# Performance work log

Hardware: AMD Instinct MI355X
Metric: run time of the kernel (lower is better)

The kernel has to match this reference:

```python
"""Hybrid decoder block: parallel gated differential-attention and gated-linear-attention branches.

Inputs: x (BATCH, SEQ, D_MODEL) float32 plus learned parameters (per-layer tensors stacked on a
leading DEPTH axis). Sixteen learned meta tokens are prepended (positions 0..15), the layer stack
runs over SEQ+16 positions causally, a final RMSNorm is applied and the meta positions are dropped.
Output: (BATCH, SEQ, D_MODEL).
"""
import math
import jax, jax.numpy as jnp
from jax import lax
import numpy as np

D_MODEL = 1024
BATCH = 4
SEQ = 4096
DEPTH = 1

N_META = 16
ROPE_THETA = 500000.0
NORM_EPS = 1e-5

DA_HEADS = 8
DA_HEAD_DIM = 64
DA_V_DIM = 2 * DA_HEAD_DIM
DA_QK_WIDTH = DA_HEADS * 2 * DA_HEAD_DIM
DA_WIDTH = DA_HEADS * DA_V_DIM
DA_ROT_DIM = DA_HEAD_DIM // 4
Q_BLOCK = 128

GLA_HEADS = 4
GLA_KEY_DIM = D_MODEL // 2
GLA_VAL_DIM = D_MODEL
GLA_DK = GLA_KEY_DIM // GLA_HEADS
GLA_DV = GLA_VAL_DIM // GLA_HEADS
GLA_GATE_RANK = 16
GLA_GATE_NORMALIZER = 16.0
GLA_CHUNK = 64

IN_SPLITS = (DA_QK_WIDTH, DA_QK_WIDTH, DA_WIDTH, DA_WIDTH,
             GLA_KEY_DIM, GLA_KEY_DIM, GLA_VAL_DIM, GLA_VAL_DIM,
             GLA_GATE_RANK,
             D_MODEL, D_MODEL)
W_IN_COLS = 4 * 1024 + 512 + 512 + 1024 + 1024 + 16 + 2 * 1024


def rms_norm(x, w, eps=NORM_EPS):
    xf = x.astype(jnp.float32)
    y = xf * lax.rsqrt(jnp.mean(xf * xf, axis=-1, keepdims=True) + eps)
    return (y * w.astype(jnp.float32)).astype(x.dtype)


def partial_rope(x, pos):
    half = DA_ROT_DIM // 2
    inv_freq = ROPE_THETA ** (-jnp.arange(half, dtype=jnp.float32) / half)
    ang = pos.astype(jnp.float32)[:, None] * inv_freq[None, :]
    cos, sin = jnp.cos(ang), jnp.sin(ang)
    xr = x[..., :DA_ROT_DIM].astype(jnp.float32)
    x1, x2 = xr[..., :half], xr[..., half:]
    rot = jnp.concatenate([x1 * cos - x2 * sin, x2 * cos + x1 * sin], axis=-1).astype(x.dtype)
    return jnp.concatenate([rot, x[..., DA_ROT_DIM:]], axis=-1)


def diff_attn_block(q1, q2, q_pos, k1, k2, v, k_pos, lam):
    scale = DA_HEAD_DIM ** -0.5
    mask = k_pos[None, :] <= q_pos[:, None]

    def probs(q, k):
        s = jnp.einsum("bhqd,bhkd->bhqk", q, k).astype(jnp.float32) * scale
        return jax.nn.softmax(jnp.where(mask, s, -jnp.inf), axis=-1)

    p = probs(q1, k1) - lam * probs(q2, k2)
    return jnp.einsum("bhqk,bhkv->bhqv", p.astype(v.dtype), v)


def diff_attention(q1, q2, k1, k2, v, pos, lam):
    B, H, L, d = q1.shape
    S = L - N_META
    nb = S // Q_BLOCK
    o_meta = diff_attn_block(q1[:, :, :N_META], q2[:, :, :N_META], pos[:N_META],
                             k1[:, :, :N_META], k2[:, :, :N_META], v[:, :, :N_META],
                             pos[:N_META], lam)

    def blocks(t):
        return t[:, :, N_META:].reshape(B, H, nb, Q_BLOCK, t.shape[-1]).transpose(2, 0, 1, 3, 4)

    pos_b = pos[N_META:].reshape(nb, Q_BLOCK)
    o_real = lax.map(lambda a: diff_attn_block(a[0], a[1], a[2], k1, k2, v, pos, lam),
                     (blocks(q1), blocks(q2), pos_b))
    o_real = o_real.transpose(1, 2, 0, 3, 4).reshape(B, H, S, v.shape[-1])
    return jnp.concatenate([o_meta, o_real], axis=2)


def gla_chunk(state, q, k, v, lg):
    f32 = jnp.float32
    C = q.shape[2]
    qf = q.astype(f32) * (GLA_DK ** -0.5)
    kf, vf = k.astype(f32), v.astype(f32)
    b = jnp.cumsum(lg.astype(f32), axis=2)
    causal = jnp.tril(jnp.ones((C, C), dtype=bool))[None, None, :, :, None]
    decay = jnp.exp(jnp.where(causal, b[:, :, :, None, :] - b[:, :, None, :, :], -jnp.inf))
    a = jnp.einsum("bhtc,bhjc,bhtjc->bhtj", qf, kf, decay)
    o = (jnp.einsum("bhtj,bhjv->bhtv", a, vf)
         + jnp.einsum("bhtc,bhcv->bhtv", qf * jnp.exp(b), state))
    b_last = b[:, :, -1]
    new_state = (jnp.exp(b_last)[..., None] * state
                 + jnp.einsum("bhjc,bhjv->bhcv", kf * jnp.exp(b_last[:, :, None, :] - b), vf))
    return new_state, o.astype(v.dtype)


def gla(q, k, v, lg):
    B, H, L, _ = q.shape
    S = L - N_META
    nc = S // GLA_CHUNK
    s0 = jnp.zeros((B, H, GLA_DK, GLA_DV), jnp.float32)
    s1, o_meta = gla_chunk(s0, q[:, :, :N_META], k[:, :, :N_META], v[:, :, :N_META], lg[:, :, :N_META])

    def chunks(t):
        return t[:, :, N_META:].reshape(B, H, nc, GLA_CHUNK, t.shape[-1]).transpose(2, 0, 1, 3, 4)

    _, o_real = lax.scan(lambda st, xs: gla_chunk(st, *xs), s1,
                         (chunks(q), chunks(k), chunks(v), chunks(lg)))
    o_real = o_real.transpose(1, 2, 0, 3, 4).reshape(B, H, S, GLA_DV)
    return jnp.concatenate([o_meta, o_real], axis=2)


def hybrid_layer(h, pos, lam_init, norm_w, w_in, lam_q1, lam_k1, lam_q2, lam_k2, da_subln_w,
                 gla_gate_w2, gla_gate_b, gla_norm_w, w_branch_a, w_branch_b, w_out):
    B, L, _ = h.shape
    u = rms_norm(h, norm_w)
    proj = u @ w_in
    (a_q, a_k, a_v, a_z, g_q, g_k, g_v, g_z, g_lr, gate_a, gate_b) = jnp.split(
        proj, list(np.cumsum(IN_SPLITS)[:-1]), axis=-1)

    qa = a_q.reshape(B, L, DA_HEADS, 2, DA_HEAD_DIM).transpose(3, 0, 2, 1, 4)
    ka = a_k.reshape(B, L, DA_HEADS, 2, DA_HEAD_DIM).transpose(3, 0, 2, 1, 4)
    va = a_v.reshape(B, L, DA_HEADS, DA_V_DIM).transpose(0, 2, 1, 3)
    q1, q2 = partial_rope(qa[0], pos), partial_rope(qa[1], pos)
    k1, k2 = partial_rope(ka[0], pos), partial_rope(ka[1], pos)
    lam = (jnp.exp(jnp.sum(lam_q1.astype(jnp.float32) * lam_k1.astype(jnp.float32)))
           - jnp.exp(jnp.sum(lam_q2.astype(jnp.float32) * lam_k2.astype(jnp.float32)))
           + lam_init)
    o_a = diff_attention(q1, q2, k1, k2, va, pos, lam)
    o_a = rms_norm(o_a, da_subln_w) * (1.0 - lam_init)
    o_a = o_a.transpose(0, 2, 1, 3).reshape(B, L, DA_WIDTH) * jax.nn.silu(a_z)
    y_a = o_a @ w_branch_a

    qb = g_q.reshape(B, L, GLA_HEADS, GLA_DK).transpose(0, 2, 1, 3)
    kb = g_k.reshape(B, L, GLA_HEADS, GLA_DK).transpose(0, 2, 1, 3)
    vb = g_v.reshape(B, L, GLA_HEADS, GLA_DV).transpose(0, 2, 1, 3)
    gk = (g_lr @ gla_gate_w2 + gla_gate_b).astype(jnp.float32)
    lg = (jax.nn.log_sigmoid(gk) / GLA_GATE_NORMALIZER).reshape(B, L, GLA_HEADS, GLA_DK).transpose(0, 2, 1, 3)
    o_b = rms_norm(gla(qb, kb, vb, lg), gla_norm_w)
    o_b = o_b.transpose(0, 2, 1, 3).reshape(B, L, GLA_VAL_DIM) * jax.nn.silu(g_z)
    y_b = o_b @ w_branch_b

    merged = jax.nn.sigmoid(gate_a) * y_a + jax.nn.sigmoid(gate_b) * y_b
    return h + merged @ w_out


def setup_inputs(seed: int = 0) -> dict:
    key = jax.random.key(seed)
    ks = jax.random.split(key, 17)
    f32 = jnp.float32
    n = lambda k, shape, s: jax.random.normal(k, shape, f32) * s
    return {
        "x": n(ks[0], (BATCH, SEQ, D_MODEL), 1.0),
        "meta_tokens": n(ks[1], (N_META, D_MODEL), 1.0),
        "norm_w": 1.0 + n(ks[2], (DEPTH, D_MODEL), 0.02),
        "w_in": n(ks[3], (DEPTH, D_MODEL, W_IN_COLS), D_MODEL ** -0.5),
        "lam_q1": n(ks[4], (DEPTH, DA_HEAD_DIM), 0.1),
        "lam_k1": n(ks[5], (DEPTH, DA_HEAD_DIM), 0.1),
        "lam_q2": n(ks[6], (DEPTH, DA_HEAD_DIM), 0.1),
        "lam_k2": n(ks[7], (DEPTH, DA_HEAD_DIM), 0.1),
        "da_subln_w": 1.0 + n(ks[8], (DEPTH, DA_V_DIM), 0.02),
        "gla_gate_w2": n(ks[9], (DEPTH, GLA_GATE_RANK, GLA_KEY_DIM), GLA_GATE_RANK ** -0.5),
        "gla_gate_b": n(ks[10], (DEPTH, GLA_KEY_DIM), 0.01),
        "gla_norm_w": 1.0 + n(ks[11], (DEPTH, GLA_DV), 0.02),
        "w_branch_a": n(ks[12], (DEPTH, DA_WIDTH, D_MODEL), DA_WIDTH ** -0.5),
        "w_branch_b": n(ks[13], (DEPTH, GLA_VAL_DIM, D_MODEL), GLA_VAL_DIM ** -0.5),
        "w_out": n(ks[14], (DEPTH, D_MODEL, D_MODEL), D_MODEL ** -0.5),
        "final_norm_w": 1.0 + n(ks[15], (D_MODEL,), 0.02),
    }


def reference(x, meta_tokens, norm_w, w_in, lam_q1, lam_k1, lam_q2, lam_k2, da_subln_w,
              gla_gate_w2, gla_gate_b, gla_norm_w, w_branch_a, w_branch_b, w_out, final_norm_w):
    B, S, D = x.shape
    meta = jnp.broadcast_to(meta_tokens.astype(x.dtype)[None], (B, N_META, D))
    h = jnp.concatenate([meta, x], axis=1)
    pos = jnp.arange(N_META + S, dtype=jnp.int32)
    for layer in range(DEPTH):
        lam_init = 0.8 - 0.6 * math.exp(-0.3 * layer)
        h = hybrid_layer(h, pos, lam_init, norm_w[layer], w_in[layer], lam_q1[layer], lam_k1[layer],
                         lam_q2[layer], lam_k2[layer], da_subln_w[layer], gla_gate_w2[layer],
                         gla_gate_b[layer], gla_norm_w[layer], w_branch_a[layer], w_branch_b[layer],
                         w_out[layer])
    return rms_norm(h, final_norm_w)[:, N_META:]
```

## Files before the change

### kernel.hip

```cpp
#include <hip/hip_runtime.h>
#include <hip/hip_cooperative_groups.h>
#include <cstdio>
#include <cstdint>
namespace cg = cooperative_groups;

#ifndef MULTI_LAUNCH
#define MULTI_LAUNCH 0
#endif
#ifndef PROBE_REP
#define PROBE_REP 0
#endif

typedef unsigned short bf16_t;
typedef short bf16x8 __attribute__((ext_vector_type(8)));
typedef float f32x4 __attribute__((ext_vector_type(4)));
typedef float f32x2 __attribute__((ext_vector_type(2)));
typedef float f32x16 __attribute__((ext_vector_type(16)));
typedef unsigned u32x4 __attribute__((ext_vector_type(4)));
typedef unsigned u32x2 __attribute__((ext_vector_type(2)));
typedef __bf16 bfv2 __attribute__((ext_vector_type(2)));

#define DI __device__ __forceinline__
#define MFMA32(a, b, c) __builtin_amdgcn_mfma_f32_32x32x16_bf16((a), (b), (c), 0, 0, 0)
#define MFMA16(a, b, c) __builtin_amdgcn_mfma_f32_16x16x32_bf16((a), (b), (c), 0, 0, 0)
// ... 702 lines not shown
        unsigned char* sK_ = lds + (buf_) * A_STAGE; unsigned char* sV_ = sK_ + A_KB;                                         \
        _Pragma("unroll") for (int i = 0; i < 2; ++i) { const int pi = tid + 512 * i, row = pi >> 4, c = pi & 15;              \
            *(u32x4*)(sK_ + row * A_KROWB + c * 16) = KR[i]; }                                                                \
        _Pragma("unroll") for (int i = 0; i < 2; ++i) { const int pi = tid + 512 * i, dv = pi >> 3, c = pi & 7;                \
            unsigned char* d_ = sV_ + dv * A_VROWB + (c >> 1) * 32 + 8 * (c & 1); u32x2 a_, b_; a_.x = VR[i].x; a_.y = VR[i].y; b_.x = VR[i].z; b_.y = VR[i].w; \
            *(u32x2*)d_ = a_; *(u32x2*)(d_ + 16) = b_; }                                                                      \
    }
    {
        const bf16_t* km_ = akm + (size_t)krow_ * 1024 + hd * 128 + kc_ * 8;
        k0r[0] = *(const u32x4*)km_; k0r[1] = *(const u32x4*)(km_ + 32 * 1024);
        const bf16_t* vm_ = avTm + (size_t)(hd * 128 + vdv_) * 64 + vc_ * 8;
        v0r[0] = *(const u32x4*)vm_; v0r[1] = *(const u32x4*)(vm_ + 64 * 64);
    }
    A_STORE(k0r, v0r, 0);
    __syncthreads();
    for (int tt = 0; tt < T; ++tt) {
        if (tt + 1 < T) A_LOAD_REAL(k0r, v0r);
        attn_tile(lds + (tt & 1) * A_STAGE, lds + (tt & 1) * A_STAGE + A_KB, tt, qb, qs, sub, l31, h, qf, O, m, l);
        if (tt + 1 < T) A_STORE(k0r, v0r, (tt + 1) & 1);
        __syncthreads();
    }
#undef A_LOAD_REAL
#undef A_STORE
    float lam;
    {
        const float a_ = wave_sum(p.lq1[lane] * p.lk1[lane]);
        const float b_ = wave_sum(p.lq2[lane] * p.lk2[lane]);
        lam = expf(a_) - expf(b_) + 0.2f;
    }
    const float ltot = l + __shfl_xor(l, 32);
    const float linv = 1.0f / ltot;
    float* ex = (float*)lds;
    if (sub == 1) {
#pragma unroll
        for (int d = 0; d < 4; ++d)
#pragma unroll
            for (int i = 0; i < 16; ++i) { ex[(rt * 32 + l31) * 129 + d * 32 + (i & 3) + 8 * (i >> 2) + 4 * h] = O[d][i] * linv; if (i == 15) __builtin_amdgcn_sched_barrier(0); }
    }
    __syncthreads();
    if (sub == 0) {
        float ss = 0.f;
#pragma unroll
        for (int d = 0; d < 4; ++d)
#pragma unroll
            for (int i = 0; i < 16; ++i) {
                const float o2 = ex[(rt * 32 + l31) * 129 + d * 32 + (i & 3) + 8 * (i >> 2) + 4 * h];
                const float o = O[d][i] * linv - lam * o2;
                O[d][i] = o; ss += o * o;
                if (i == 15) __builtin_amdgcn_sched_barrier(0);
            }
        ss += __shfl_xor(ss, 32);
        const float rstd = 1.0f / sqrtf(ss * (1.0f / 128.0f) + EPS);
#pragma unroll
        for (int d = 0; d < 4; ++d)
#pragma unroll
            for (int g = 0; g < 4; ++g) {
                bf16_t* zp = az + grow * 1024 + hd * 128 + d * 32 + 8 * g + 4 * h;
                const u32x2 zz = *(const u32x2*)zp;
                u32x2 o;
                o.x = pk2(O[d][4 * g] * rstd * siluf_(bflo(zz.x)), O[d][4 * g + 1] * rstd * siluf_(bfhi(zz.x)));
                o.y = pk2(O[d][4 * g + 2] * rstd * siluf_(bflo(zz.y)), O[d][4 * g + 3] * rstd * siluf_(bfhi(zz.y)));
                *(u32x2*)zp = o;
                if (g == 3) __builtin_amdgcn_sched_barrier(0);
            }
    }
    __syncthreads();
}

constexpr int L_KROWB = 272, L_VROWB = 144, L_SROWB = 272;
constexpr int GLA_DL = 4;
#define L_BAR() { asm volatile("s_waitcnt lgkmcnt(0)" ::: "memory"); __builtin_amdgcn_s_barrier(); asm volatile("" ::: "memory"); }
template <int DL>
DI void gla_item(const Params& p, unsigned char* lds, int b, int hh, int sl) {
    constexpr int SLW = 32 * DL, NVP = SLW / 64;
    constexpr int L_K = 0, L_V = 64 * L_KROWB, L_S = L_V + SLW * L_VROWB;
    const int tid = opaque_tid(), lane = tid & 63, wave = tid >> 6, l15 = lane & 15, g = lane >> 4;
    const int tt = wave & 3, dvt = wave >> 2;
    unsigned char* ws = p.ws;
    unsigned char* dout = (unsigned char*)p.out;
    const bf16_t* gq = (const bf16_t*)(dout + DO_GQ);
    const bf16_t* gk = (const bf16_t*)(dout + DO_GK);
    const bf16_t* gvT = (const bf16_t*)(ws + OFF_GVT);
    const bf16_t* ktt = (const bf16_t*)(ws + OFF_WIN_T);
    const float* dec = (const float*)(ws + OFF_DEC);
    bf16_t* gz = (bf16_t*)(ws + OFF_GZ);
    float* ssqb = (float*)(ws + OFF_SSQB);
    unsigned char* sK = lds + L_K; unsigned char* sV = lds + L_V; unsigned char* sS = lds + L_S;
    for (int i = tid; i < SLW * L_SROWB / 4; i += 512) ((unsigned*)sS)[i] = 0u;
    f32x4 sacc[DL][2];
#pragma unroll
    for (int dl = 0; dl < DL; ++dl)
#pragma unroll
        for (int c = 0; c < 2; ++c) sacc[dl][c] = (f32x4){0.f, 0.f, 0.f, 0.f};
    u32x4 nk[2]; u32x4 nv[NVP]; bf16x8 nq[4]; bf16x8 nkt[2][2]; float nd[2]; u32x2 ngz[DL];
    const int cc0 = 16 * (2 * tt) + l15;
    const int dv0 = 16 * (dvt * DL);
    const int krow_ = tid >> 4, kc_ = tid & 15, vdv_ = tid >> 3, vc_ = tid & 7;
    const bf16_t* kp = gk + ((size_t)b * 4096 + krow_) * 512 + hh * 128 + kc_ * 8;
    const bf16_t* vp_ = gvT + ((size_t)(b * 4 + hh) * 256 + sl * SLW + vdv_) * 4096 + vc_ * 8;
    const bf16_t* ktp = ktt + ((size_t)(b * 4 + hh) * 128 + cc0) * 4096 + 8 * g;
    const float* dp = dec + (size_t)b * 64 * 512 + hh * 128 + cc0;
    const bf16_t* qp = gq + ((size_t)b * 4096 + 16 * tt + l15) * 512 + hh * 128 + 8 * g;
    bf16_t* gzp = gz + ((size_t)b * 4096 + 16 * tt + l15) * 1024 + hh * 256 + sl * SLW + dv0 + 4 * g;
#define L_LOAD_META()                                                                                                         \
    {                                                                                                                         \
        const bf16_t* km_ = (const bf16_t*)(ws + OFF_KTM) + (size_t)krow_ * 512 + hh * 128 + kc_ * 8;                         \
        nk[0] = *(const u32x4*)km_; nk[1] = *(const u32x4*)(km_ + 32 * 512);                                                  \
        _Pragma("unroll") for (int i = 0; i < NVP; ++i)                                                                       \
            nv[i] = *(const u32x4*)((const bf16_t*)(ws + OFF_GVTM) + (size_t)(hh * 256 + sl * SLW + vdv_ + 64 * i) * 64 + vc_ * 8); \
        _Pragma("unroll") for (int ct = 0; ct < 2; ++ct) _Pragma("unroll") for (int ks = 0; ks < 2; ++ks)                     \
            nkt[ct][ks] = *(const bf16x8*)((const bf16_t*)(ws + OFF_KTTM) + (size_t)(hh * 128 + cc0 + 16 * ct) * 64 + 32 * ks + 8 * g); \
        _Pragma("unroll") for (int ct = 0; ct < 2; ++ct) nd[ct] = ((const float*)(ws + OFF_DECM))[hh * 128 + cc0 + 16 * ct];  \
        _Pragma("unroll") for (int ks = 0; ks < 4; ++ks) nq[ks] = (bf16x8){0, 0, 0, 0, 0, 0, 0, 0};                           \
        _Pragma("unroll") for (int dl = 0; dl < DL; ++dl) ngz[dl] = (u32x2){0u, 0u};                                          \
    }
#define L_LOAD_REAL()                                                                                                         \
    {                                                                                                                         \
        nk[0] = *(const u32x4*)kp; nk[1] = *(const u32x4*)(kp + 32 * 512); kp += 64 * 512;                                    \
        _Pragma("unroll") for (int i = 0; i < NVP; ++i) nv[i] = *(const u32x4*)(vp_ + (size_t)(64 * i) * 4096);               \
        vp_ += 64;                                                                                                            \
        _Pragma("unroll") for (int ct = 0; ct < 2; ++ct) _Pragma("unroll") for (int ks = 0; ks < 2; ++ks)                     \
            nkt[ct][ks] = *(const bf16x8*)(ktp + (size_t)(16 * ct) * 4096 + 32 * ks);                                         \
        ktp += 64;                                                                                                            \
        nd[0] = dp[0]; nd[1] = dp[16]; dp += 512;                                                                             \
        _Pragma("unroll") for (int ks = 0; ks < 4; ++ks) nq[ks] = *(const bf16x8*)(qp + 32 * ks);                             \
        qp += 64 * 512;                                                                                                       \
        _Pragma("unroll") for (int dl = 0; dl < DL; ++dl) ngz[dl] = *(const u32x2*)(gzp + 16 * dl);                           \
        gzp += 64 * 1024;                                                                                                     \
    }
#define L_STORE()                                                                                                             \
    {                                                                                                                         \
        _Pragma("unroll") for (int i = 0; i < 2; ++i) { const int pi = tid + 512 * i, row = pi >> 4, c = pi & 15;              \
            *(u32x4*)(sK + row * L_KROWB + c * 16) = nk[i]; }                                                                 \
        _Pragma("unroll") for (int i = 0; i < NVP; ++i) *(u32x4*)(sV + (vdv_ + 64 * i) * L_VROWB + vc_ * 16) = nv[i];          \
    }
    L_LOAD_META();
    L_STORE();
    for (int n = 0; n <= 64; ++n) {
        bf16x8 cq[4], ckt[2][2]; float cd[2]; u32x2 cgz[DL];
#pragma unroll
        for (int ks = 0; ks < 4; ++ks) cq[ks] = nq[ks];
#pragma unroll
        for (int ct = 0; ct < 2; ++ct) { cd[ct] = nd[ct]; ckt[ct][0] = nkt[ct][0]; ckt[ct][1] = nkt[ct][1]; }
#pragma unroll
        for (int dl = 0; dl < DL; ++dl) cgz[dl] = ngz[dl];
        L_BAR();
        if (n + 1 <= 64) L_LOAD_REAL();
        if (n > 0) {
            f32x4 at[4];
#pragma unroll
            for (int jt = 0; jt < 4; ++jt) at[jt] = (f32x4){0.f, 0.f, 0.f, 0.f};
#pragma unroll
            for (int jt = 0; jt < 4; ++jt)
#pragma unroll
                for (int ks = 0; ks < 4; ++ks) {
                    const bf16x8 kf = *(const bf16x8*)(sK + (jt * 16 + l15) * L_KROWB + (ks * 32 + 8 * g) * 2);
                    at[jt] = MFMA16(kf, cq[ks], at[jt]);
                }
            const int tl = 16 * tt + l15;
#pragma unroll
            for (int jt = 0; jt < 4; ++jt)
#pragma unroll
                for (int i = 0; i < 4; ++i) if (16 * jt + 4 * g + i > tl) at[jt][i] = 0.f;
            bf16x8 pa[2];
#pragma unroll
            for (int s2 = 0; s2 < 2; ++s2) {
                u32x4 t;
                t.x = pk2(at[2 * s2][0], at[2 * s2][1]); t.y = pk2(at[2 * s2][2], at[2 * s2][3]);
                t.z = pk2(at[2 * s2 + 1][0], at[2 * s2 + 1][1]); t.w = pk2(at[2 * s2 + 1][2], at[2 * s2 + 1][3]);
                pa[s2] = __builtin_bit_cast(bf16x8, t);
            }
            const size_t row = (size_t)b * 4096 + (n - 1) * 64 + 16 * tt + l15;
#pragma unroll
            for (int dl = 0; dl < DL; ++dl) {
                const int dvr = dv0 + 16 * dl + l15;
                f32x4 o = (f32x4){0.f, 0.f, 0.f, 0.f};
#pragma unroll
                for (int s2 = 0; s2 < 2; ++s2) {
                    const unsigned char* vp = sV + dvr * L_VROWB + (32 * s2 + 4 * g) * 2;
                    const u32x2 lo = *(const u32x2*)vp, hi = *(const u32x2*)(vp + 32);
                    u32x4 vv; vv.x = lo.x; vv.y = lo.y; vv.z = hi.x; vv.w = hi.y;
                    o = MFMA16(__builtin_bit_cast(bf16x8, vv), pa[s2], o);
                }
#pragma unroll
                for (int ks = 0; ks < 4; ++ks) {
                    const bf16x8 sf = *(const bf16x8*)(sS + dvr * L_SROWB + (ks * 32 + 8 * g) * 2);
                    o = MFMA16(sf, cq[ks], o);
                }
                float ss = (o[0] * o[0] + o[1] * o[1]) + (o[2] * o[2] + o[3] * o[3]);
                ss += __shfl_xor(ss, 16); ss += __shfl_xor(ss, 32);
                u32x2 ov;
                ov.x = pk2(o[0] * siluf_(bflo(cgz[dl].x)), o[1] * siluf_(bfhi(cgz[dl].x)));
                ov.y = pk2(o[2] * siluf_(bflo(cgz[dl].y)), o[3] * siluf_(bfhi(cgz[dl].y)));
                *(u32x2*)(gz + row * 1024 + hh * 256 + sl * SLW + dv0 + 16 * dl + 4 * g) = ov;
                if (g == 0) ssqb[(row * 4 + hh) * 16 + sl * 2 * DL + dvt * DL + dl] = ss;
            }
        }
#pragma unroll
        for (int dl = 0; dl < DL; ++dl) {
#pragma unroll
            for (int ks = 0; ks < 2; ++ks) {
                const bf16x8 vf = *(const bf16x8*)(sV + (dv0 + 16 * dl + l15) * L_VROWB + (32 * ks + 8 * g) * 2);
                sacc[dl][0] = MFMA16(vf, ckt[0][ks], sacc[dl][0]);
                sacc[dl][1] = MFMA16(vf, ckt[1][ks], sacc[dl][1]);
            }
#pragma unroll
            for (int ct = 0; ct < 2; ++ct)
#pragma unroll
                for (int i = 0; i < 4; ++i) sacc[dl][ct][i] *= cd[ct];
        }
        L_BAR();
#pragma unroll
        for (int dl = 0; dl < DL; ++dl)
#pragma unroll
            for (int ct = 0; ct < 2; ++ct)
#pragma unroll
                for (int i = 0; i < 4; ++i)
                    *(bf16_t*)(sS + (dv0 + 16 * dl + 4 * g + i) * L_SROWB + (cc0 + 16 * ct) * 2) = f2bf(sacc[dl][ct][i]);
        if (n + 1 <= 64) L_STORE();
    }
#undef L_LOAD_META
#undef L_LOAD_REAL
#undef L_STORE
    __syncthreads();
}

DI void phase2(const Params& p, unsigned char* lds) {
    const int tid = opaque_tid();
    volatile unsigned* sItem = (volatile unsigned*)(lds + LDS_ITEM);
    constexpr unsigned NSL = 8 / GLA_DL, N_GLA = 2 * NSL, N_ATT = 128;
    if (tid == 0) sItem[1] = 0u;
    for (;;) {
        if (tid == 0) {
            unsigned* heads = (unsigned*)(p.ws + OFF_CTR);
            const unsigned x0 = (unsigned)__builtin_amdgcn_s_getreg((3 << 11) | 20) & 7u;
            unsigned k = sItem[1], it = 0xffffffffu;
            while (k < 8u) {
                const unsigned x = (x0 + k) & 7u;
                const unsigned got = atomicAdd(heads + x, 1u);
                if (got < N_GLA + N_ATT) { it = got | (x << 16); break; }
                ++k;
            }
            sItem[1] = k; sItem[0] = it;
        }
        __syncthreads();
        const unsigned item = (unsigned)__builtin_amdgcn_readfirstlane((int)sItem[0]);
        __syncthreads();
        if (item == 0xffffffffu) break;
        const unsigned x = item >> 16, idx = item & 0xffffu;
        if (idx < N_GLA) { const unsigned gi = x * N_GLA + idx; gla_item<GLA_DL>(p, lds, gi / (4 * NSL), (gi / NSL) & 3, gi % NSL); }
        else { const unsigned a = idx - N_GLA, pair = 4 * x + (a >> 5); attn_item(p, lds, pair & 3, pair >> 2, 31 - (int)(a & 31)); }
    }
}

DI void phase25(const Params& p, unsigned char* lds) {
    const int tid = opaque_tid(), lane = tid & 63, wave = tid >> 6;
    const float* ssqb = (const float*)(p.ws + OFF_SSQB);
    bf16_t* gz = (bf16_t*)(p.ws + OFF_GZ);
    for (int it = blockIdx.x; it < MROWS / 8; it += gridDim.x) {
        const size_t row = (size_t)it * 8 + wave;
        float s = ssqb[(row * 4 + (lane >> 4)) * 16 + (lane & 15)];
        s += __shfl_xor(s, 1); s += __shfl_xor(s, 2); s += __shfl_xor(s, 4); s += __shfl_xor(s, 8);
        const float r = 1.0f / sqrtf(s * (1.0f / 256.0f) + EPS);
        u32x4* ptr = (u32x4*)(gz + row * 1024 + lane * 16);
#pragma unroll
        for (int j = 0; j < 2; ++j) {
            u32x4 u = ptr[j], o;
            o.x = pk2(bflo(u.x) * r, bfhi(u.x) * r); o.y = pk2(bflo(u.y) * r, bfhi(u.y) * r);
            o.z = pk2(bflo(u.z) * r, bfhi(u.z) * r); o.w = pk2(bflo(u.w) * r, bfhi(u.w) * r);
            ptr[j] = o;
        }
    }
}

template <int PASS>
struct EpiMerge {
    static constexpr bool PERM = false, AFTER_DRAIN = false;
    unsigned char* ws;
    DI void operator()(const pg8::f32x4 (&acc)[2][2][4][2], const pg8::Unit& u, int wr, int wc, int fr, int fq) const {
        const unsigned char* sg = ws + (PASS == 0 ? OFF_SGB : OFF_SGA);
        bf16_t* merged = (bf16_t*)(ws + OFF_AK);
#pragma unroll
        for (int ai = 0; ai < 2; ++ai)
#pragma unroll
            for (int m = 0; m < 4; ++m) {
                const size_t tok = (size_t)u.pm * 256 + ai * 128 + wr * 64 + m * 16 + fr;
#pragma unroll
                for (int bj = 0; bj < 2; ++bj)
#pragma unroll
                    for (int n = 0; n < 2; ++n) {
                        const size_t off = tok * 1024 + u.pn * 256 + bj * 128 + wc * 32 + n * 16 + 4 * fq;
                        const unsigned ug = *(const unsigned*)(sg + off);
                        const float q = 1.0f / 255.0f;
                        float m0 = (float)(ug & 255u) * q * acc[ai][bj][m][n][0], m1 = (float)((ug >> 8) & 255u) * q * acc[ai][bj][m][n][1];
                        float m2 = (float)((ug >> 16) & 255u) * q * acc[ai][bj][m][n][2], m3 = (float)(ug >> 24) * q * acc[ai][bj][m][n][3];
                        if (PASS == 1) { const u32x2 t = *(const u32x2*)(merged + off); m0 += bflo(t.x); m1 += bfhi(t.x); m2 += bflo(t.y); m3 += bfhi(t.y); }
                        u32x2 o; o.x = pk2(m0, m1); o.y = pk2(m2, m3);
                        *(u32x2*)(merged + off) = o;
                    }
            }
    }
};
struct EpiOut {
    static constexpr bool PERM = false, AFTER_DRAIN = false;
    unsigned char* ws; const float* x; float* out;
    DI void operator()(const pg8::f32x4 (&acc)[2][2][4][2], const pg8::Unit& u, int wr, int wc, int fr, int fq) const {
        float* ssqh = (float*)(ws + OFF_SSQH);
#pragma unroll
        for (int ai = 0; ai < 2; ++ai)
#pragma unroll
            for (int m = 0; m < 4; ++m) {
                const size_t tok = (size_t)u.pm * 256 + ai * 128 + wr * 64 + m * 16 + fr;
                float ss = 0.f;
#pragma unroll
                for (int bj = 0; bj < 2; ++bj)
#pragma unroll
                    for (int n = 0; n < 2; ++n) {
                        const size_t off = tok * 1024 + u.pn * 256 + bj * 128 + wc * 32 + n * 16 + 4 * fq;
                        const f32x4 xv = *(const f32x4*)(x + off);
                        f32x4 o;
                        o.x = xv.x + acc[ai][bj][m][n][0]; o.y = xv.y + acc[ai][bj][m][n][1];
                        o.z = xv.z + acc[ai][bj][m][n][2]; o.w = xv.w + acc[ai][bj][m][n][3];
                        ss += (o.x * o.x + o.y * o.y) + (o.z * o.z + o.w * o.w);
                        *(f32x4*)(out + off) = o;
                    }
                ss += __shfl_xor(ss, 16); ss += __shfl_xor(ss, 32);
                if (fq == 0) ssqh[tok * 16 + u.pn * 4 + wc] = ss;
            }
    }
};
DI void phase3(const Params& p, unsigned char* lds) {
    SchedSq S;
    {
        pg8::Gemm g; g.A = (const bf16_t*)(p.ws + OFF_GZ); g.Bt = (const bf16_t*)(p.ws + OFF_WB_T); g.M = MROWS; g.N = 1024; g.K = 1024;
        EpiMerge<0> E; E.ws = p.ws;
        pg8::gemm_phase<EpiMerge<0>, SchedSq, true, true>((PG8_LAS unsigned char*)lds, g, S, E);
    }
    {
        pg8::Gemm g; g.A = (const bf16_t*)(p.ws + OFF_AZ); g.Bt = (const bf16_t*)(p.ws + OFF_WA_T); g.M = MROWS; g.N = 1024; g.K = 1024;
        EpiMerge<1> E; E.ws = p.ws;
        pg8::gemm_phase<EpiMerge<1>, SchedSq, true, true>((PG8_LAS unsigned char*)lds, g, S, E);
    }
}
DI void phase4(const Params& p, unsigned char* lds) {
    SchedSq S;
    pg8::Gemm g; g.A = (const bf16_t*)(p.ws + OFF_AK); g.Bt = (const bf16_t*)(p.ws + OFF_WO_T); g.M = MROWS; g.N = 1024; g.K = 1024;
    EpiOut E; E.ws = p.ws; E.x = p.x; E.out = p.out;
    pg8::gemm_phase<EpiOut, SchedSq, true, true>((PG8_LAS unsigned char*)lds, g, S, E);
}

DI void phase5(const Params& p, unsigned char* lds) {
    const int tid = opaque_tid(), lane = tid & 63, wave = tid >> 6;
    const float* ssqh = (const float*)(p.ws + OFF_SSQH);
    for (int it = blockIdx.x; it < MROWS / 8; it += gridDim.x) {
        const size_t row = (size_t)it * 8 + wave;
        float s = lane < 16 ? ssqh[row * 16 + lane] : 0.f;
        s = wave_sum(s);
        const float rstd = 1.0f / sqrtf(s * (1.0f / 1024.0f) + EPS);
        f32x4* orow = (f32x4*)(p.out + row * 1024) + lane;
        const f32x4* wrow = (const f32x4*)p.final_w + lane;
#pragma unroll
        for (int j = 0; j < 4; ++j) {
            f32x4 v = orow[64 * j]; const f32x4 w = wrow[64 * j];
            v.x = v.x * rstd * w.x; v.y = v.y * rstd * w.y; v.z = v.z * rstd * w.z; v.w = v.w * rstd * w.w;
            orow[64 * j] = v;
        }
    }
}

#define XB_TMO      128
#define XB_XCNT(j)  (256  + 64 * (j))
#define XB_XSUB(j)  (1280 + 64 * (j))
#define XB_XGEN(j)  (2304 + 64 * (j))
#define XB_TOP      3328
#define XB_TOPGEN   3392
#define XCD_BAR_WORDS 3456
#define XB_SPIN_CAP (1u << 18)
#define LAS __attribute__((address_space(3)))
DI unsigned xb_ld(unsigned* p)              { return __hip_atomic_load(p, __ATOMIC_RELAXED, __HIP_MEMORY_SCOPE_AGENT); }
DI unsigned xb_add(unsigned* p, unsigned v) { return __hip_atomic_fetch_add(p, v, __ATOMIC_RELAXED, __HIP_MEMORY_SCOPE_AGENT); }
DI unsigned xb_xcc_id() { return (unsigned)__builtin_amdgcn_s_getreg((3 << 11) | 20) & 0xFu; }
#define XB_SPIN(cond, bar) do { unsigned _sp = 0; while (cond) { __builtin_amdgcn_s_sleep(1); \
    if ((++_sp & 255u) == 0u) { if (xb_ld(&(bar)[XB_TMO])) break; if (_sp > XB_SPIN_CAP) { atomicAdd(&(bar)[XB_TMO], 1u); break; } } } } while (0)
struct XcdBarrier { unsigned* bar; unsigned x; volatile LAS unsigned* st; };
DI XcdBarrier xcd_barrier_post(unsigned* bar, volatile LAS unsigned* st) {
    XcdBarrier b; b.bar = bar; b.x = xb_xcc_id(); b.st = st;
    if (threadIdx.x == 0) (void)xb_add(&bar[XB_XCNT(b.x)], 1u);
    return b;
}
DI void xcd_barrier_complete(unsigned* bar, unsigned x, unsigned& nloc, unsigned& nx) {
    const unsigned G = gridDim.x * gridDim.y * gridDim.z;
    unsigned sum, cnt, mine, sp = 0u;
    for (;;) {
        sum = 0u; cnt = 0u; mine = 0u;
#pragma unroll
        for (unsigned j = 0; j < 16; ++j) { const unsigned c = xb_ld(&bar[XB_XCNT(j)]); sum += c; cnt += (c > 0u) ? 1u : 0u; mine = (j == x) ? c : mine; }
        if (sum == G) break;
        __builtin_amdgcn_s_sleep(1);
        if ((++sp & 255u) == 0u) { if (xb_ld(&bar[XB_TMO])) break; if (sp > XB_SPIN_CAP) { atomicAdd(&bar[XB_TMO], 1u); break; } }
    }
    nloc = mine > 0u ? mine : 1u; nx = cnt > 0u ? cnt : 1u;
}
DI void xcd_barrier(const XcdBarrier& b) {
    asm volatile("s_waitcnt vmcnt(0)" ::: "memory");
    __syncthreads();
    if (threadIdx.x == 0) {
        unsigned* bar = b.bar;
        __builtin_amdgcn_s_waitcnt(0);
        unsigned nloc = b.st[0], nx = b.st[1];
        if (nloc == 0u) { xcd_barrier_complete(bar, b.x, nloc, nx); b.st[0] = nloc; b.st[1] = nx; }
        const unsigned old = xb_add(&bar[XB_XSUB(b.x)], 1u);
        const unsigned gen = old / nloc;
        if (old + 1u == (gen + 1u) * nloc) {
            __builtin_amdgcn_fence(__ATOMIC_RELEASE, "agent");
            asm volatile("s_waitcnt vmcnt(0)" ::: "memory");
            const unsigned og = xb_add(&bar[XB_TOP], 1u);
            const unsigned tg = og / nx;
            if (og + 1u == (tg + 1u) * nx) xb_add(&bar[XB_TOPGEN], 1u);
            else XB_SPIN(xb_ld(&bar[XB_TOPGEN]) == tg, bar);
            __builtin_amdgcn_fence(__ATOMIC_ACQUIRE, "agent");
            xb_add(&bar[XB_XGEN(b.x)], 1u);
            asm volatile("s_waitcnt vmcnt(0)" ::: "memory");
        } else {
            XB_SPIN(xb_ld(&bar[XB_XGEN(b.x)]) == gen, bar);
            __builtin_amdgcn_fence(__ATOMIC_ACQUIRE, "agent");
            asm volatile("s_waitcnt vmcnt(0)" ::: "memory");
        }
    }
    __syncthreads();
}

DI void run_phase(const Params& p, unsigned char* lds, int ph) {
    switch (ph) {
        case 0: phase0(p, lds); break;
        case 1: phase1(p, lds); break;
        case 2: phase15(p, lds); break;
        case 3: phase2(p, lds); break;
        case 4: phase25(p, lds); phase3(p, lds); break;
        case 5: phase4(p, lds); break;
        default: phase5(p, lds); break;
    }
}

__global__ void __launch_bounds__(512) hybrid_fwd(Params p) {
    extern __shared__ __attribute__((aligned(16))) unsigned char lds[];
#if MULTI_LAUNCH
    run_phase(p, lds, p.phase_lo);
#else
    cg::grid_group grid = cg::this_grid();
    if (p.phase_lo == 77) grid.sync();
    {
        volatile LAS unsigned* st = (volatile LAS unsigned*)(lds + LDS_ITEM + 16);
        if (threadIdx.x == 0) { st[0] = 0u; st[1] = 0u; }
        __syncthreads();
        (void)xcd_barrier_post((unsigned*)(p.ws + OFF_XBAR), st);
    }
#define GRID_BARRIER() { XcdBarrier xb_; xb_.bar = (unsigned*)(p.ws + OFF_XBAR); xb_.x = xb_xcc_id(); xb_.st = (volatile LAS unsigned*)(lds + LDS_ITEM + 16); xcd_barrier(xb_); }
    phase0(p, lds); GRID_BARRIER();
    phase1(p, lds); GRID_BARRIER();
    phase15(p, lds); GRID_BARRIER();
    phase2(p, lds); GRID_BARRIER();
    phase25(p, lds); GRID_BARRIER();
    phase3(p, lds); GRID_BARRIER();
    phase4(p, lds); GRID_BARRIER();
    phase5(p, lds);
#endif
}

extern "C" void kernel_launch(void* const* d_in, const int* in_sizes, int n_in, void* d_out, int out_size, void* d_ws, size_t ws_size, hipStream_t stream) {
    static int grid = 0;
    if (grid == 0) {
        int dev = 0, cus = 0, per_cu = 0;
        hipGetDevice(&dev);
        hipDeviceGetAttribute(&cus, hipDeviceAttributeMultiprocessorCount, dev);
        hipFuncSetAttribute((const void*)hybrid_fwd, hipFuncAttributeMaxDynamicSharedMemorySize, LDS_BYTES);
        hipOccupancyMaxActiveBlocksPerMultiprocessor(&per_cu, (const void*)hybrid_fwd, 512, LDS_BYTES);
        if (per_cu < 1) per_cu = 1;
        if (per_cu > 1) per_cu = 1;
        if (cus <= 0) cus = 256;
        grid = cus * per_cu;
    }
    hipMemsetAsync((unsigned char*)d_ws + OFF_CTR, 0, 256, stream);
    hipMemsetAsync((unsigned char*)d_ws + OFF_XBAR, 0, 16384, stream);
    Params p{};
    p.x = (const float*)d_in[0]; p.meta = (const float*)d_in[1]; p.norm_w = (const float*)d_in[2]; p.w_in = (const float*)d_in[3];
    p.lq1 = (const float*)d_in[4]; p.lk1 = (const float*)d_in[5]; p.lq2 = (const float*)d_in[6]; p.lk2 = (const float*)d_in[7];
    p.subln_w = (const float*)d_in[8]; p.gate_w2 = (const float*)d_in[9]; p.gate_b = (const float*)d_in[10]; p.gla_norm_w = (const float*)d_in[11];
    p.wa = (const float*)d_in[12]; p.wb = (const float*)d_in[13]; p.wo = (const float*)d_in[14]; p.final_w = (const float*)d_in[15];
    p.out = (float*)d_out; p.ws = (unsigned char*)d_ws;
#if MULTI_LAUNCH
    for (int ph = 0; ph < 7; ++ph) {
        p.phase_lo = ph; p.phase_hi = ph + 1;
        hipLaunchKernelGGL(hybrid_fwd, dim3(grid), dim3(512), LDS_BYTES, stream, p);
    }
#else
    p.phase_lo = 0; p.phase_hi = 7;
    void* args[] = {&p};
    hipError_t e = hipLaunchCooperativeKernel((const void*)hybrid_fwd, dim3(grid), dim3(512), args, LDS_BYTES, stream);
    if (e != hipSuccess) fprintf(stderr, "cooperative launch failed: %s (grid %d)\n", hipGetErrorString(e), grid);
#endif
}
```

Measured before the change: 1.108 ms.

## Fuse final RMSNorm into output GEMM epilogue with per-row-tile counters

Measured after the change: 1.098 ms. About the same (-0.9%).

```diff
diff --git a/kernel.hip b/kernel.hip
--- a/kernel.hip
+++ b/kernel.hip
@@ -1028,10 +1028,11 @@
     }
 };
 struct EpiOut {
-    static constexpr bool PERM = false, AFTER_DRAIN = false;
-    unsigned char* ws; const float* x; float* out;
-    DI void operator()(const pg8::f32x4 (&acc)[2][2][4][2], const pg8::Unit& u, int wr, int wc, int fr, int fq) const {
+    static constexpr bool PERM = false, AFTER_DRAIN = true;
+    unsigned char* ws; const float* x; float* out; const float* fw;
+    DI void fused(pg8::f32x4 (&acc)[2][2][4][2], const pg8::Unit& u, int wr, int wc, int fr, int fq, PG8_LAS unsigned char* lds, int wid, int lane) const {
         float* ssqh = (float*)(ws + OFF_SSQH);
+        unsigned* pcnt = (unsigned*)(ws + OFF_XBAR + 14336) + u.pm;
 #pragma unroll
         for (int ai = 0; ai < 2; ++ai)
 #pragma unroll
@@ -1044,14 +1045,45 @@
                     for (int n = 0; n < 2; ++n) {
                         const size_t off = tok * 1024 + u.pn * 256 + bj * 128 + wc * 32 + n * 16 + 4 * fq;
                         const f32x4 xv = *(const f32x4*)(x + off);
-                        f32x4 o;
-                        o.x = xv.x + acc[ai][bj][m][n][0]; o.y = xv.y + acc[ai][bj][m][n][1];
-                        o.z = xv.z + acc[ai][bj][m][n][2]; o.w = xv.w + acc[ai][bj][m][n][3];
+                        f32x4 o = acc[ai][bj][m][n];
+                        o.x += xv.x; o.y += xv.y; o.z += xv.z; o.w += xv.w;
+                        acc[ai][bj][m][n] = o;
                         ss += (o.x * o.x + o.y * o.y) + (o.z * o.z + o.w * o.w);
-                        *(f32x4*)(out + off) = o;
                     }
                 ss += __shfl_xor(ss, 16); ss += __shfl_xor(ss, 32);
                 if (fq == 0) ssqh[tok * 16 + u.pn * 4 + wc] = ss;
+            }
+        asm volatile("s_waitcnt vmcnt(0)" ::: "memory");
+        __syncthreads();
+        if (threadIdx.x == 0) {
+            __builtin_amdgcn_fence(__ATOMIC_RELEASE, "agent");
+            asm volatile("s_waitcnt vmcnt(0)" ::: "memory");
+            __hip_atomic_fetch_add(pcnt, 1u, __ATOMIC_RELAXED, __HIP_MEMORY_SCOPE_AGENT);
+            unsigned spins = 0u;
+            while (__hip_atomic_load(pcnt, __ATOMIC_RELAXED, __HIP_MEMORY_SCOPE_AGENT) < 4u && ++spins < (1u << 22)) __builtin_amdgcn_s_sleep(1);
+            __builtin_amdgcn_fence(__ATOMIC_ACQUIRE, "agent");
+            asm volatile("s_waitcnt vmcnt(0)" ::: "memory");
+        }
+        __syncthreads();
+#pragma unroll
+        for (int ai = 0; ai < 2; ++ai)
+#pragma unroll
+            for (int m = 0; m < 4; ++m) {
+                const size_t tok = (size_t)u.pm * 256 + ai * 128 + wr * 64 + m * 16 + fr;
+                const f32x4* sp = (const f32x4*)(ssqh + tok * 16);
+                const f32x4 a = sp[0], b2 = sp[1], c = sp[2], d = sp[3];
+                const float s = ((a.x + a.y) + (a.z + a.w)) + ((b2.x + b2.y) + (b2.z + b2.w)) + ((c.x + c.y) + (c.z + c.w)) + ((d.x + d.y) + (d.z + d.w));
+                const float rstd = 1.0f / sqrtf(s * (1.0f / 1024.0f) + EPS);
+#pragma unroll
+                for (int bj = 0; bj < 2; ++bj)
+#pragma unroll
+                    for (int n = 0; n < 2; ++n) {
+                        const int col = u.pn * 256 + bj * 128 + wc * 32 + n * 16 + 4 * fq;
+                        const f32x4 w = *(const f32x4*)(fw + col);
+                        f32x4 o = acc[ai][bj][m][n];
+                        o.x = o.x * rstd * w.x; o.y = o.y * rstd * w.y; o.z = o.z * rstd * w.z; o.w = o.w * rstd * w.w;
+                        *(f32x4*)(out + tok * 1024 + col) = o;
+                    }
             }
     }
 };
@@ -1071,8 +1103,8 @@
 DI void phase4(const Params& p, unsigned char* lds) {
     SchedSq S;
     pg8::Gemm g; g.A = (const bf16_t*)(p.ws + OFF_AK); g.Bt = (const bf16_t*)(p.ws + OFF_WO_T); g.M = MROWS; g.N = 1024; g.K = 1024;
-    EpiOut E; E.ws = p.ws; E.x = p.x; E.out = p.out;
-    pg8::gemm_phase<EpiOut, SchedSq, true, true>((PG8_LAS unsigned char*)lds, g, S, E);
+    EpiOut E; E.ws = p.ws; E.x = p.x; E.out = p.out; E.fw = p.final_w;
+    pg8::gemm_phase<EpiOut, SchedSq, false, true>((PG8_LAS unsigned char*)lds, g, S, E);
 }
 
 DI void phase5(const Params& p, unsigned char* lds) {
@@ -1188,8 +1220,7 @@
     phase2(p, lds); GRID_BARRIER();
     phase25(p, lds); GRID_BARRIER();
     phase3(p, lds); GRID_BARRIER();
-    phase4(p, lds); GRID_BARRIER();
-    phase5(p, lds);
+    phase4(p, lds);
 #endif
 }
 
```
